# Performance work log

Measured on AMD Instinct MI355X. Metric: run time of the kernel, lower is better.

Reference implementation:

```python
"""One inference step (4 layers) of a parallel-gated hybrid decoder trunk.

Each layer: h = RMSNorm_pre(x); one combined input projection of h gives
  [q | k | v | attn gate | conv GLU a | conv GLU b | conv gate | merge gate A | merge gate C].
  Branch A: LongNet-style dilated causal attention, 12 heads of 64 in 3 head groups with
    (window, dilation) = (128,1), (512,4), (2048,16); each query gathers keys at distances
    0, d, 2d, ..., window; group outputs (paired head-slot-wise) are reweighted by their
    softmax denominators; partial rotary (theta 5e5) on the first 16 dims of every head;
    output * silu(attn gate) -> W_attn_out (768 -> D_MODEL).
  Branch C: Conformer conv module: GLU(a, b) -> causal depthwise conv (width 31) ->
    per-token LayerNorm over channels -> swish -> * silu(conv gate) -> W_conv_out (768 -> D_MODEL).
  merge = sigmoid(gA) * yA + sigmoid(gC) * yC; out = RMSNorm_post(merge @ W_out); x <- x + out.

Inputs:
  x_prompt (BATCH, SEQ, D_MODEL), positions 0..SEQ-1
  x_sample (DEC_BATCH, DEC_SEQ, D_MODEL), positions PAST_LEN..PAST_LEN+DEC_SEQ-1
  cache_k{g}, cache_v{g} (DEPTH, DEC_BATCH, min(W_g, PAST_LEN), 4, 64): last rows of rotated K / V
    of head group g (oldest first), g = 0,1,2 with W = 128, 512, 2048
  state_conv (DEPTH, DEC_BATCH, 30, 768): last 30 GLU outputs (depthwise conv inputs)
  weights stacked over DEPTH.
Output tuple:
  (y_prompt (BATCH, SEQ, D_MODEL), y_sample (DEC_BATCH, DEC_SEQ, D_MODEL),
   p_k0, p_v0, p_k1, p_v1, p_k2, p_v2  each (DEPTH, BATCH, min(W_g, SEQ), 4, 64),
   p_conv (DEPTH, BATCH, 30, 768),
   s_k0, s_v0, s_k1, s_v1, s_k2, s_v2  each (DEPTH, DEC_BATCH, min(W_g, PAST_LEN+DEC_SEQ), 4, 64),
   s_conv (DEPTH, DEC_BATCH, 30, 768))
"""
import functools
import jax, jax.numpy as jnp
from jax import lax
import numpy as np


D_MODEL = 1024
BATCH = 8
SEQ = 2048
DEPTH = 4
DEC_BATCH = 32
DEC_SEQ = 1
PAST_LEN = 8192

HEAD_DIM = 64
HEADS_PER_GROUP = 4
GROUPS = ((128, 1), (512, 4), (2048, 16))
N_GROUPS = len(GROUPS)
N_HEADS = HEADS_PER_GROUP * N_GROUPS
ATTN_WIDTH = N_HEADS * HEAD_DIM
CONV_WIDTH = (3 * D_MODEL) // 4
CONV_K = 31
ROT_DIM = HEAD_DIM // 4
ROPE_THETA = 500000.0
QBLK = 128
RMS_EPS = 1e-6
LN_EPS = 1e-5
IN_SIZES = (ATTN_WIDTH, ATTN_WIDTH, ATTN_WIDTH, ATTN_WIDTH,
            CONV_WIDTH, CONV_WIDTH, CONV_WIDTH, D_MODEL, D_MODEL)
IN_COLS = sum(IN_SIZES)


def rmsnorm(x, g):
    xf = x.astype(jnp.float32)
    y = xf * lax.rsqrt(jnp.mean(xf * xf, axis=-1, keepdims=True) + RMS_EPS)
    return (y * g.astype(jnp.float32)).astype(x.dtype)


def layernorm(x, g, b):
    xf = x.astype(jnp.float32)
    mu = jnp.mean(xf, axis=-1, keepdims=True)
    xc = xf - mu
    var = jnp.mean(xc * xc, axis=-1, keepdims=True)
    y = xc * lax.rsqrt(var + LN_EPS) * g.astype(jnp.float32) + b.astype(jnp.float32)
    return y.astype(x.dtype)


def partial_rope(x, pos):
    inv = jnp.power(jnp.float32(ROPE_THETA), -jnp.arange(0, ROT_DIM, 2, dtype=jnp.float32) / ROT_DIM)
    ang = pos.astype(jnp.float32)[:, None] * inv[None, :]
    cos = jnp.cos(ang)[None, :, None, :]
    sin = jnp.sin(ang)[None, :, None, :]
    xr = x[..., :ROT_DIM].astype(jnp.float32)
    x1, x2 = xr[..., :ROT_DIM // 2], xr[..., ROT_DIM // 2:]
    rot = jnp.concatenate([x1 * cos - x2 * sin, x2 * cos + x1 * sin], axis=-1)
    return jnp.concatenate([rot.astype(x.dtype), x[..., ROT_DIM:]], axis=-1)


def group_attend(q, k_ext, v_ext, key_idx, valid):
    kg = k_ext[:, key_idx]
    vg = v_ext[:, key_idx]
    s = jnp.einsum('bqhd,bqkhd->bhqk', q, kg).astype(jnp.float32) * (HEAD_DIM ** -0.5)
    s = jnp.where(valid[None, None], s, jnp.finfo(jnp.float32).min)
    m = jnp.max(s, axis=-1, keepdims=True)
    p = jnp.exp(s - m)
    den = jnp.sum(p, axis=-1, keepdims=True)
    o = jnp.einsum('bhqk,bqkhd->bqhd', p.astype(vg.dtype), vg).astype(jnp.float32)
    o = o / jnp.transpose(den, (0, 2, 1, 3))
    lse = (m + jnp.log(den))[..., 0]
    return o, lse


def combine_groups(outs, lses, dtype):
    alpha = jax.nn.softmax(jnp.stack(lses, axis=0), axis=0)
    parts = [o * jnp.transpose(alpha[g], (0, 2, 1))[..., None] for g, o in enumerate(outs)]
    y = jnp.concatenate(parts, axis=2)
    return y.reshape(y.shape[0], y.shape[1], ATTN_WIDTH).astype(dtype)


def attn_prompt(q, k, v):
    B, S = q.shape[0], q.shape[1]
    i = jnp.arange(QBLK)
    kps, vps, states_k, states_v = [], [], [], []
    for g, (W, d) in enumerate(GROUPS):
        hs = slice(g * HEADS_PER_GROUP, (g + 1) * HEADS_PER_GROUP)
        kg, vg = k[:, :, hs], v[:, :, hs]
        kps.append(jnp.pad(kg, ((0, 0), (W, 0), (0, 0), (0, 0))))
        vps.append(jnp.pad(vg, ((0, 0), (W, 0), (0, 0), (0, 0))))
        keep = min(W, S)
        states_k.append(kg[:, S - keep:])
        states_v.append(vg[:, S - keep:])

    def block(b):
        s0 = b * QBLK
        qb = lax.dynamic_slice_in_dim(q, s0, QBLK, axis=1)
        outs, lses = [], []
        for g, (W, d) in enumerate(GROUPS):
            hs = slice(g * HEADS_PER_GROUP, (g + 1) * HEADS_PER_GROUP)
            j = jnp.arange(W // d + 1)
            kb = lax.dynamic_slice_in_dim(kps[g], s0, W + QBLK, axis=1)
            vb = lax.dynamic_slice_in_dim(vps[g], s0, W + QBLK, axis=1)
            key_idx = W + i[:, None] - d * j[None, :]
            valid = (s0 + i[:, None] - d * j[None, :]) >= 0
            o, l = group_attend(qb[:, :, hs], kb, vb, key_idx, valid)
            outs.append(o)
            lses.append(l)
        return combine_groups(outs, lses, q.dtype)

    y = lax.map(block, jnp.arange(S // QBLK))
    y = jnp.transpose(y, (1, 0, 2, 3)).reshape(B, S, ATTN_WIDTH)
    return y, (states_k, states_v)


def attn_sample(q, k, v, caches_k, caches_v):
    T = q.shape[1]
    i = jnp.arange(T)
    outs, lses, states_k, states_v = [], [], [], []
    for g, (W, d) in enumerate(GROUPS):
        hs = slice(g * HEADS_PER_GROUP, (g + 1) * HEADS_PER_GROUP)
        ck, cv = caches_k[g], caches_v[g]
        L = ck.shape[1]
        ke = jnp.concatenate([ck.astype(k.dtype), k[:, :, hs]], axis=1)
        ve = jnp.concatenate([cv.astype(v.dtype), v[:, :, hs]], axis=1)
        j = jnp.arange(W // d + 1)
        key_idx = L + i[:, None] - d * j[None, :]
        valid = key_idx >= 0
        o, l = group_attend(q[:, :, hs], ke, ve, jnp.maximum(key_idx, 0), valid)
        outs.append(o)
        lses.append(l)
        keep = min(W, L + T)
        states_k.append(ke[:, L + T - keep:])
        states_v.append(ve[:, L + T - keep:])
    return combine_groups(outs, lses, q.dtype), (states_k, states_v)


def causal_dwconv(u_ext, w):
    C = u_ext.shape[-1]
    return lax.conv_general_dilated(u_ext, w[:, None, :].astype(u_ext.dtype), window_strides=(1,),
                                    padding='VALID', dimension_numbers=('NWC', 'WIO', 'NWC'),
                                    feature_group_count=C)


def conv_prompt(u, w):
    ext = jnp.pad(u, ((0, 0), (CONV_K - 1, 0), (0, 0)))
    return causal_dwconv(ext, w), u[:, u.shape[1] - (CONV_K - 1):]


def conv_sample(u, w, buf):
    ext = jnp.concatenate([buf.astype(u.dtype), u], axis=1)
    return causal_dwconv(ext, w), ext[:, ext.shape[1] - (CONV_K - 1):]


def trunk_layer(x, pos, attn_mixer, conv_mixer, w_in, w_ao, w_co, w_o, cw, ln_g, ln_b, g_pre, g_post):
    B, S = x.shape[0], x.shape[1]
    h = rmsnorm(x, g_pre)
    z = h @ w_in
    q, k, v, ga, ca, cb, gc, ma, mc = jnp.split(z, list(np.cumsum(IN_SIZES)[:-1]), axis=-1)
    q = partial_rope(q.reshape(B, S, N_HEADS, HEAD_DIM), pos)
    k = partial_rope(k.reshape(B, S, N_HEADS, HEAD_DIM), pos)
    v = v.reshape(B, S, N_HEADS, HEAD_DIM)
    a, kv_state = attn_mixer(q, k, v)
    ya = (a * jax.nn.silu(ga)) @ w_ao
    u = ca * jax.nn.sigmoid(cb)
    cdw, conv_state = conv_mixer(u, cw)
    yc = (jax.nn.silu(layernorm(cdw, ln_g, ln_b)) * jax.nn.silu(gc)) @ w_co
    merged = jax.nn.sigmoid(ma) * ya + jax.nn.sigmoid(mc) * yc
    out = rmsnorm(merged @ w_o, g_post)
    return x + out, kv_state, conv_state


def setup_inputs(seed: int = 0) -> dict:
    key = jax.random.key(seed)
    ks = jax.random.split(key, 20)
    f32 = jnp.float32
    d = {}
    d['x_prompt'] = jax.random.normal(ks[0], (BATCH, SEQ, D_MODEL), f32)
    d['x_sample'] = jax.random.normal(ks[1], (DEC_BATCH, DEC_SEQ, D_MODEL), f32)
    for g, (W, _) in enumerate(GROUPS):
        L = min(W, PAST_LEN)
        shp = (DEPTH, DEC_BATCH, L, HEADS_PER_GROUP, HEAD_DIM)
        d['cache_k%d' % g] = jax.random.normal(ks[2 + 2 * g], shp, f32)
        d['cache_v%d' % g] = jax.random.normal(ks[3 + 2 * g], shp, f32)
    d['state_conv'] = jax.random.normal(ks[8], (DEPTH, DEC_BATCH, CONV_K - 1, CONV_WIDTH), f32)
    d['w_in'] = jax.random.normal(ks[9], (DEPTH, D_MODEL, IN_COLS), f32) * D_MODEL ** -0.5
    d['w_attn_out'] = jax.random.normal(ks[10], (DEPTH, ATTN_WIDTH, D_MODEL), f32) * ATTN_WIDTH ** -0.5
    d['w_conv_out'] = jax.random.normal(ks[11], (DEPTH, CONV_WIDTH, D_MODEL), f32) * CONV_WIDTH ** -0.5
    d['w_out'] = jax.random.normal(ks[12], (DEPTH, D_MODEL, D_MODEL), f32) * D_MODEL ** -0.5
    d['conv_w'] = jax.random.normal(ks[13], (DEPTH, CONV_K, CONV_WIDTH), f32) * CONV_K ** -0.5
    d['conv_ln_g'] = 1.0 + 0.02 * jax.random.normal(ks[14], (DEPTH, CONV_WIDTH), f32)
    d['conv_ln_b'] = 0.02 * jax.random.normal(ks[15], (DEPTH, CONV_WIDTH), f32)
    d['norm_pre'] = 1.0 + 0.02 * jax.random.normal(ks[16], (DEPTH, D_MODEL), f32)
    d['norm_post'] = 1.0 + 0.02 * jax.random.normal(ks[17], (DEPTH, D_MODEL), f32)
    return d


def reference(x_prompt, x_sample, cache_k0, cache_v0, cache_k1, cache_v1, cache_k2, cache_v2,
              state_conv, w_in, w_attn_out, w_conv_out, w_out, conv_w, conv_ln_g, conv_ln_b,
              norm_pre, norm_post):
    pos_p = jnp.arange(x_prompt.shape[1], dtype=jnp.int32)
    pos_s = PAST_LEN + jnp.arange(x_sample.shape[1], dtype=jnp.int32)
    yp, ys = x_prompt, x_sample
    pk = [[] for _ in GROUPS]
    pv = [[] for _ in GROUPS]
    sk = [[] for _ in GROUPS]
    sv = [[] for _ in GROUPS]
    pc, sc = [], []
    for l in range(DEPTH):
        params = (w_in[l], w_attn_out[l], w_conv_out[l], w_out[l], conv_w[l],
                  conv_ln_g[l], conv_ln_b[l], norm_pre[l], norm_post[l])
        yp, (kst, vst), cst = trunk_layer(yp, pos_p, attn_prompt, conv_prompt, *params)
        for g in range(N_GROUPS):
            pk[g].append(kst[g])
            pv[g].append(vst[g])
        pc.append(cst)
        s_attn = functools.partial(attn_sample,
                                   caches_k=(cache_k0[l], cache_k1[l], cache_k2[l]),
                                   caches_v=(cache_v0[l], cache_v1[l], cache_v2[l]))
        s_conv = functools.partial(conv_sample, buf=state_conv[l])
        ys, (kst, vst), cst = trunk_layer(ys, pos_s, s_attn, s_conv, *params)
        for g in range(N_GROUPS):
            sk[g].append(kst[g])
            sv[g].append(vst[g])
        sc.append(cst)
    return (yp, ys,
            jnp.stack(pk[0]), jnp.stack(pv[0]), jnp.stack(pk[1]), jnp.stack(pv[1]),
            jnp.stack(pk[2]), jnp.stack(pv[2]), jnp.stack(pc),
            jnp.stack(sk[0]), jnp.stack(sv[0]), jnp.stack(sk[1]), jnp.stack(sv[1]),
            jnp.stack(sk[2]), jnp.stack(sv[2]), jnp.stack(sc))
```

## Files before the change

### kernel.hip

```cpp
#include <hip/hip_runtime.h>
#include <cstdio>
#include <cstdint>

#ifndef MK_N_LAUNCHES
#define MK_N_LAUNCHES 1
#endif

#define LAS __attribute__((address_space(3)))
#define GAS __attribute__((address_space(1)))
typedef unsigned short bf16_t;
typedef short bf16x8 __attribute__((ext_vector_type(8)));
typedef short s16x4 __attribute__((ext_vector_type(4)));
typedef float f32x4 __attribute__((ext_vector_type(4)));
typedef float f32x2 __attribute__((ext_vector_type(2)));
typedef float f32x16 __attribute__((ext_vector_type(16)));
typedef unsigned u32x4 __attribute__((ext_vector_type(4)));
typedef unsigned u32x2 __attribute__((ext_vector_type(2)));

constexpr int D_MODEL = 1024, BATCH = 8, SEQ = 2048, DEPTH = 4, DEC_BATCH = 32;
constexpr int MP = BATCH * SEQ;
constexpr int MR = MP + DEC_BATCH;
constexpr int MPAD = 16640;
constexpr int ZN = 7424;
constexpr int ZC_Q = 0, ZC_K = 768, ZC_V = 1536, ZC_GA = 2304, ZC_CA = 3072, ZC_CB = 3840, ZC_GC = 4608, ZC_MA = 5376, ZC_MC = 6400;
// ... 18 lines not shown
constexpr size_t O_END = O_SC + SZ_SC;
static_assert(O_END == 240697344ull, "output size");

constexpr size_t MiB = 1u << 20;
constexpr size_t WS_CTL = 0, CTL_ZERO_BYTES = 2 * MiB;
constexpr size_t WS_XB1 = 1 * MiB;
constexpr size_t WS_XB2 = WS_XB1 + (size_t)16384 * 4 * 8;
constexpr size_t WS_ROPE = 2 * MiB;
constexpr size_t WS_WIN = 3 * MiB;
constexpr size_t SZ_WIN1 = (size_t)ZN * 1024 * 2;
constexpr size_t WS_WAO = WS_WIN + 4 * SZ_WIN1;
constexpr size_t SZ_WAO1 = (size_t)1024 * 768 * 2;
constexpr size_t WS_WCO = WS_WAO + 4 * SZ_WAO1;
constexpr size_t WS_WO = WS_WCO + 4 * SZ_WAO1;
constexpr size_t SZ_WO1 = (size_t)1024 * 1024 * 2;
constexpr size_t WS_H = WS_WO + 4 * SZ_WO1;
constexpr size_t WS_Z = WS_H + (size_t)MPAD * 1024 * 2;
constexpr size_t WS_A2 = WS_Z + (size_t)MPAD * ZN * 2;
constexpr size_t WS_C2 = WS_A2 + (size_t)MPAD * 768 * 2;
constexpr size_t WS_MG = WS_C2 + (size_t)MPAD * 768 * 2;
constexpr size_t WS_R = WS_MG + (size_t)MPAD * 1024 * 2;
constexpr size_t WS_LSE = WS_R + (size_t)MPAD * 1024 * 4;
constexpr size_t WS_CWT = WS_LSE + (size_t)MPAD * 16 * 4;
constexpr size_t WS_RS = WS_CWT + (size_t)4 * 768 * 32 * 4;
constexpr size_t WS_END = WS_RS + (size_t)MP * 4;

constexpr int CW_BAR = 4096;
constexpr int CW_SVC = 8192;
constexpr int CW_RANK = 9216;
constexpr int CW_XL = 9728;
constexpr int CW_XC = 19456, CW_XP = 19968;
constexpr int CW_XA = 18432;
constexpr int CW_PAN1 = 10240, CW_PAN2 = 14336;
constexpr int NSVC = 24, NG1 = 232;

constexpr int RING_BYTES = 131072;
constexpr int LDSCTL_OFF = 150528;
constexpr int MISC_OFF = LDSCTL_OFF + 320;
constexpr int LDS_BYTES = LDSCTL_OFF + 1024;
constexpr int NWAVES = 8;

#define RLX_AGENT __ATOMIC_RELAXED, __HIP_MEMORY_SCOPE_AGENT
#define LDS_WAIT() asm volatile("s_waitcnt lgkmcnt(0)" ::: "memory")
#define VM_WAIT() asm volatile("s_waitcnt vmcnt(0)" ::: "memory")

__device__ __forceinline__ unsigned cvt_pk_bf16(float lo, float hi) { unsigned r; asm volatile("v_cvt_pk_bf16_f32 %0, %1, %2" : "=v"(r) : "v"(lo), "v"(hi)); return r; }
__device__ __forceinline__ void st_wt16(bf16_t* p, bf16_t v) { __hip_atomic_store(p, v, __ATOMIC_RELAXED, __HIP_MEMORY_SCOPE_AGENT); }
__device__ __forceinline__ void st_wt32(float* p, float v) { __hip_atomic_store((unsigned*)p, __float_as_uint(v), __ATOMIC_RELAXED, __HIP_MEMORY_SCOPE_AGENT); }
__device__ __forceinline__ void st_wt64(void* p, u32x2 v) { __hip_atomic_store((unsigned long long*)p, ((unsigned long long)v.y << 32) | v.x, __ATOMIC_RELAXED, __HIP_MEMORY_SCOPE_AGENT); }
__device__ __forceinline__ void st16f_wt(void* p, f32x4 v) { asm volatile("global_store_dwordx4 %0, %1, off sc1\n\ts_nop 1" :: "v"((GAS void*)p), "v"(v) : "memory"); }
__device__ __forceinline__ float bf_lo(unsigned u) { return __uint_as_float(u << 16); }
__device__ __forceinline__ float bf_hi(unsigned u) { return __uint_as_float(u & 0xffff0000u); }
__device__ __forceinline__ float bf1(bf16_t u) { return __uint_as_float(((unsigned)u) << 16); }
__device__ __forceinline__ float sigmoidf_(float x) { return __builtin_amdgcn_rcpf(1.0f + __expf(-x)); }
__device__ __forceinline__ float siluf_(float x) { return x * __builtin_amdgcn_rcpf(1.0f + __expf(-x)); }
__device__ __forceinline__ float wave_sum(float v) {
#pragma unroll
    for (int o = 1; o < 64; o <<= 1) v += __shfl_xor(v, o);
    return v;
}
__device__ __forceinline__ float wave_max(float v) {
#pragma unroll
    for (int o = 1; o < 64; o <<= 1) v = fmaxf(v, __shfl_xor(v, o));
    return v;
}

namespace pg8 {
constexpr int BM = 256, BK = 64, HALF = 128, HTB = HALF * BK * 2, STAGE_BYTES = 8 * HTB, NXCD = 8, WGM = 8;
__host__ __device__ __forceinline__ int lds_byte(int r, int c) { const int st = (r >> 4) * 2 + (c >> 5), rr = r & 15, cc = c & 31, ob = rr * 64 + cc * 2; return st * 1024 + (ob ^ (((ob >> 9) & 1) << 5)); }
__host__ __device__ __forceinline__ void stage_rc(int b, int& R, int& C) { const int st = b / 1024, sb = b % 1024, swz = sb ^ (((sb >> 9) & 1) << 5); R = (st >> 1) * 16 + swz / 64; C = (st & 1) * 32 + (swz % 64) / 2; }
__host__ __device__ __forceinline__ int perm32(int rho) { const int n = rho >> 4, i = rho & 15; return 8 * (i >> 2) + 4 * n + (i & 3); }

struct Unit { int pm, pn, which; };

struct Sched {
    int nM, nN, nwg, G, c, NW, wgm = WGM; bool rev = false;
    const char* A[2]; const char* B[2]; size_t tstep;
    __device__ void init(int M, int N, int K, int G_, int c_, int NW_, const void* A0, const void* B0, const void* A1, const void* B1) {
        nM = M / BM; nN = N / BM; nwg = nM * nN; G = G_; c = c_; NW = NW_; A[0] = (const char*)A0; A[1] = (const char*)A1; B[0] = (const char*)B0; B[1] = (const char*)B1; tstep = (size_t)BM * K * 2; }
    __device__ bool next(int i, Unit& u) const {
        const int it = (NW == 2) ? (i >> 1) : i;
        const long L = (long)it * G + c; if (L >= nwg) return false;
        int wgid = (int)L; { const int q = nwg / NXCD, r = nwg % NXCD, xcd = wgid % NXCD, off = wgid / NXCD; wgid = (xcd < r ? xcd * (q + 1) : r * (q + 1) + (xcd - r) * q) + off; }
        if (rev) {
            const int x2 = wgid / 232, w = wgid % 232; int g, tau;
            if (w < 174) { g = w >= 87; tau = w - 87 * g; } else { g = w >= 203; tau = w - 87 - 29 * g; }
            const int j = tau >> 2;
            u.pm = x2 * 8 + g * 4 + (tau & 3); u.pn = ((unsigned)(j - 8) < 12u) ? j + 1 : 28 - j; u.which = 0; return true;
        }
        const int nig = wgm * nN, gid = wgid / nig, fm = gid * wgm, gsz = (nM - fm) < wgm ? (nM - fm) : wgm;
        u.pm = fm + ((wgid % nig) % gsz); u.pn = (wgid % nig) / gsz; u.which = (NW == 2) ? (i & 1) : 0; return true;
    }
    __device__ __forceinline__ const char* abase(const Unit& u) const { return (u.which ? A[1] : A[0]) + (size_t)u.pm * tstep; }
    __device__ __forceinline__ const char* bbase(const Unit& u) const { return (u.which ? B[1] : B[0]) + (size_t)u.pn * tstep; }
};

template <class Epi, bool ALIGN_EPI = true>
__device__ __forceinline__ void gemm_phase(LAS unsigned char* lds, const int K, const Sched& S, const Epi& E, const int tid) {
    const int wid = __builtin_amdgcn_readfirstlane(tid >> 6), lane = tid & 63, wr = wid >> 2, wc = wid & 3, fr = lane & 15, fq = lane >> 4;
    const int nt = K / BK;
    unsigned voffA[2], voffB[2];
#pragma unroll
    for (int i = 0; i < 2; ++i) { int R, C; stage_rc(tid * 16 + i * 8192, R, C); const int Rb = Epi::PERM ? ((R & ~31) + perm32(R & 31)) : R;
        voffA[i] = (unsigned)(R * K + C) * 2u; voffB[i] = (unsigned)(Rb * K + C) * 2u; }
    const size_t kstep = (size_t)(BK * 2);
    const size_t hstep = (size_t)HALF * K * 2;
    const unsigned ldsw = (unsigned)wid * 1024u;
    const int aoff = lds_byte(wr * 64 + fr, fq * 8), boff = lds_byte(wc * 32 + fr, fq * 8);
#define PG8_SA(b, h) (((b) * 2 + (h)) * HTB)
#define PG8_SB(b, h) ((4 + (b) * 2 + (h)) * HTB)
#define PG8_STAGE(bufoff, gbase, voff) do { _Pragma("unroll") for (int _i = 0; _i < 2; ++_i) \
        __builtin_amdgcn_global_load_lds((const unsigned*)((const char*)(gbase) + (voff)[_i]), (LAS unsigned*)(lds + (bufoff) + ldsw + _i * 8192), 16, 0, 0); } while (0)
#define PG8_STAGEB(bufoff, gbase, voff) do { _Pragma("unroll") for (int _i = 0; _i < 2; ++_i) \
        __builtin_amdgcn_global_load_lds((const unsigned*)((const char*)(gbase) + (voff)[_i]), (LAS unsigned*)(lds + (bufoff) + ldsw + _i * 8192), 16, 0, Epi::B_NT ? 2 : 0); } while (0)
#define PG8_LDA(dst, b, h) do { _Pragma("unroll") for (int m = 0; m < 4; ++m) _Pragma("unroll") for (int k = 0; k < 2; ++k) dst[m][k] = *(const LAS bf16x8*)(lds + PG8_SA(b, h) + aoff + m * 2048 + k * 1024); } while (0)
#define PG8_LDB(dst, b, h) do { _Pragma("unroll") for (int n = 0; n < 2; ++n) _Pragma("unroll") for (int k = 0; k < 2; ++k) dst[n][k] = *(const LAS bf16x8*)(lds + PG8_SB(b, h) + boff + n * 2048 + k * 1024); } while (0)
#define PG8_MMA(ai, bj, At, Bt) do { __builtin_amdgcn_s_setprio(1); _Pragma("unroll") for (int m = 0; m < 4; ++m) _Pragma("unroll") for (int n = 0; n < 2; ++n) _Pragma("unroll") for (int k = 0; k < 2; ++k) \
        acc[ai][bj][m][n] = __builtin_amdgcn_mfma_f32_16x16x32_bf16(Bt[n][k], At[m][k], acc[ai][bj][m][n], 0, 0, 0); __builtin_amdgcn_s_setprio(0); } while (0)
#define PG8_WAIT_V(n) asm volatile("s_waitcnt vmcnt(" #n ")" ::: "memory")
#define PG8_WAIT_L(n) asm volatile("s_waitcnt lgkmcnt(" #n ")" ::: "memory")
#define PG8_BAR __builtin_amdgcn_s_barrier()
#define PG8_SCHED __builtin_amdgcn_sched_barrier(0)
    Unit cur, nxt; int ui = 0;
    if (!S.next(0, cur)) return;
    f32x4 acc[2][2][4][2];
#pragma unroll
    for (int a = 0; a < 2; ++a)
#pragma unroll
        for (int b = 0; b < 2; ++b)
#pragma unroll
            for (int m = 0; m < 4; ++m)
#pragma unroll
                for (int n = 0; n < 2; ++n) acc[a][b][m][n] = (f32x4){0.f, 0.f, 0.f, 0.f};
    bf16x8 At[4][2], B0[2][2], B1[2][2];
    const char* cA = S.abase(cur); const char* cB = S.bbase(cur);
    PG8_STAGEB(PG8_SB(0, 0), cB, voffB); PG8_STAGEB(PG8_SB(0, 1), cB + hstep, voffB);
    if constexpr (Epi::WAIT_A) E.pre_a(cur, tid);
    PG8_STAGE(PG8_SA(0, 0), cA, voffA); PG8_STAGE(PG8_SA(0, 1), cA + hstep, voffA);
    if (wr == 1) PG8_BAR;
    PG8_WAIT_V(2); PG8_BAR;
    PG8_STAGEB(PG8_SB(1, 0), cB + kstep, voffB); PG8_STAGE(PG8_SA(1, 0), cA + kstep, voffA); PG8_STAGEB(PG8_SB(1, 1), cB + hstep + kstep, voffB);
    PG8_WAIT_V(6); PG8_BAR;
    for (;;) {
        const bool has_next = S.next(ui + 1, nxt);
        const char* nA = has_next ? S.abase(nxt) : cA; const char* nB = has_next ? S.bbase(nxt) : cB;
        for (int t = 0; t < nt; t += 2) {
            if constexpr (Epi::WAIT_MID) { if (t == nt - 4 && cur.which == 0) E.mid_wait(tid); }
            const bool last = (t == nt - 2);
            const char* a1 = cA + (size_t)(t + 1) * kstep;
            const char* a2 = last ? nA : cA + (size_t)(t + 2) * kstep; const char* b2 = last ? nB : cB + (size_t)(t + 2) * kstep;
            const char* a3 = a2 + kstep; const char* b3 = b2 + kstep;
            PG8_LDB(B0, 0, 0); PG8_LDB(B1, 0, 1); PG8_SCHED; PG8_LDA(At, 0, 0); PG8_STAGE(PG8_SA(1, 1), a1 + hstep, voffA);
            PG8_WAIT_V(8); PG8_WAIT_L(0); PG8_BAR; PG8_MMA(0, 0, At, B0); PG8_MMA(0, 1, At, B1); PG8_BAR; PG8_SCHED;
            PG8_LDA(At, 0, 1); PG8_STAGEB(PG8_SB(0, 0), b2, voffB); PG8_STAGEB(PG8_SB(0, 1), b2 + hstep, voffB); PG8_STAGE(PG8_SA(0, 0), a2, voffA);
            PG8_WAIT_V(8); PG8_WAIT_L(0); PG8_BAR; PG8_MMA(1, 0, At, B0); PG8_MMA(1, 1, At, B1); PG8_BAR; PG8_SCHED;
            PG8_LDB(B0, 1, 0); PG8_LDB(B1, 1, 1); PG8_SCHED; PG8_LDA(At, 1, 0); PG8_STAGE(PG8_SA(0, 1), a2 + hstep, voffA);
            PG8_WAIT_V(8); PG8_WAIT_L(0); PG8_BAR; PG8_MMA(0, 0, At, B0); PG8_MMA(0, 1, At, B1); PG8_BAR; PG8_SCHED;
            PG8_LDA(At, 1, 1); PG8_STAGEB(PG8_SB(1, 0), b3, voffB); PG8_STAGEB(PG8_SB(1, 1), b3 + hstep, voffB); PG8_STAGE(PG8_SA(1, 0), a3, voffA);
            PG8_WAIT_V(8); PG8_WAIT_L(0); PG8_BAR; PG8_MMA(1, 0, At, B0); PG8_MMA(1, 1, At, B1); PG8_BAR; PG8_SCHED;
        }
        if constexpr (ALIGN_EPI) { if (wr == 0) PG8_BAR; }
        if constexpr (!Epi::AFTER_DRAIN) E(acc, cur, wr, wc, fr, fq, ui);
        if (!has_next) break;
        if (!Epi::keep_acc(cur)) {
#pragma unroll
        for (int a = 0; a < 2; ++a)
#pragma unroll
            for (int b = 0; b < 2; ++b)
#pragma unroll
                for (int m = 0; m < 4; ++m)
#pragma unroll
                    for (int n = 0; n < 2; ++n) acc[a][b][m][n] = (f32x4){0.f, 0.f, 0.f, 0.f};
        }
        cur = nxt; cA = nA; cB = nB; ++ui;
        if constexpr (ALIGN_EPI) { if (wr == 1) PG8_BAR; }
    }
    PG8_WAIT_V(0);
    if constexpr (!ALIGN_EPI) { if (wr == 0) PG8_BAR; }
    PG8_BAR;
    if constexpr (Epi::AFTER_DRAIN) E.fused(acc, cur, wr, wc, fr, fq, lds, tid);
#undef PG8_SA
#undef PG8_SB
#undef PG8_STAGE
#undef PG8_STAGEB
#undef PG8_LDA
#undef PG8_LDB
#undef PG8_MMA
#undef PG8_WAIT_V
#undef PG8_WAIT_L
#undef PG8_BAR
#undef PG8_SCHED
}
}

#define XB_TMO      128
#define XB_XCNT(j)  (256  + 64 * (j))
#define XB_XSUB(j)  (1280 + 64 * (j))
#define XB_XGEN(j)  (2304 + 64 * (j))
#define XB_TOP      3328
#define XB_TOPGEN   3392
#define XCD_BAR_WORDS 3456
#define XB_SPIN_CAP (1u << 20)
__device__ __forceinline__ unsigned xb_ld(unsigned* p)              { return __hip_atomic_load(p, __ATOMIC_RELAXED, __HIP_MEMORY_SCOPE_AGENT); }
__device__ __forceinline__ unsigned xb_add(unsigned* p, unsigned v) { return __hip_atomic_fetch_add(p, v, __ATOMIC_RELAXED, __HIP_MEMORY_SCOPE_AGENT); }
__device__ __forceinline__ unsigned xb_xcc_id() { return (unsigned)__builtin_amdgcn_s_getreg((3 << 11) | 20) & 0xFu; }
#define XB_SPIN(cond, bar) do { unsigned _sp = 0; while (cond) { __builtin_amdgcn_s_sleep(1); \
    if ((++_sp & 255u) == 0u) { if (xb_ld(&(bar)[XB_TMO])) break; if (_sp > XB_SPIN_CAP) { atomicAdd(&(bar)[XB_TMO], 1u); break; } } } } while (0)
struct XcdBarrier { unsigned* bar; unsigned x; volatile LAS unsigned* st; };
__device__ __forceinline__ XcdBarrier xcd_barrier_post(unsigned* bar, volatile LAS unsigned* st) {
    XcdBarrier b; b.bar = bar; b.x = xb_xcc_id(); b.st = st;
    if (threadIdx.x == 0) (void)xb_add(&bar[XB_XCNT(b.x)], 1u);
    return b;
}
__device__ __forceinline__ void xcd_barrier_complete(unsigned* bar, unsigned x, unsigned& nloc, unsigned& nx) {
    const unsigned G = gridDim.x * gridDim.y * gridDim.z;
    unsigned sum, cnt, mine, sp = 0u;
    for (;;) {
        sum = 0u; cnt = 0u; mine = 0u;
#pragma unroll
        for (unsigned j = 0; j < 16; ++j) { const unsigned c = xb_ld(&bar[XB_XCNT(j)]); sum += c; cnt += (c > 0u) ? 1u : 0u; mine = (j == x) ? c : mine; }
        if (sum == G) break;
        __builtin_amdgcn_s_sleep(1);
        if ((++sp & 255u) == 0u) { if (xb_ld(&bar[XB_TMO])) break; if (sp > XB_SPIN_CAP) { atomicAdd(&bar[XB_TMO], 1u); break; } }
    }
    nloc = mine > 0u ? mine : 1u; nx = cnt > 0u ? cnt : 1u;
}
__device__ __forceinline__ void xcd_barrier(const XcdBarrier& b) {
    asm volatile("s_waitcnt vmcnt(0)" ::: "memory");
    __syncthreads();
    if (threadIdx.x == 0) {
        unsigned* bar = b.bar;
        __builtin_amdgcn_s_waitcnt(0);
        unsigned nloc = b.st[0], nx = b.st[1];
        if (nloc == 0u) { xcd_barrier_complete(bar, b.x, nloc, nx); b.st[0] = nloc; b.st[1] = nx; }
        const unsigned old = xb_add(&bar[XB_XSUB(b.x)], 1u);
        const unsigned gen = old / nloc;
        if (old + 1u == (gen + 1u) * nloc) {
            __builtin_amdgcn_fence(__ATOMIC_RELEASE, "agent");
            asm volatile("s_waitcnt vmcnt(0)" ::: "memory");
            const unsigned og = xb_add(&bar[XB_TOP], 1u);
            const unsigned tg = og / nx;
            if (og + 1u == (tg + 1u) * nx) xb_add(&bar[XB_TOPGEN], 1u);
            else XB_SPIN(xb_ld(&bar[XB_TOPGEN]) == tg, bar);
            __builtin_amdgcn_fence(__ATOMIC_ACQUIRE, "agent");
            xb_add(&bar[XB_XGEN(b.x)], 1u);
            asm volatile("s_waitcnt vmcnt(0)" ::: "memory");
        } else {
            XB_SPIN(xb_ld(&bar[XB_XGEN(b.x)]) == gen, bar);
            __builtin_amdgcn_fence(__ATOMIC_ACQUIRE, "agent");
            asm volatile("s_waitcnt vmcnt(0)" ::: "memory");
        }
    }
    __syncthreads();
}

__device__ __forceinline__ void xl_barrier(unsigned* ctr, unsigned target) {
    asm volatile("s_waitcnt vmcnt(0)" ::: "memory");
    __syncthreads();
    if (threadIdx.x == 0) {
        xb_add(ctr, 1u);
        unsigned sp = 0; while (xb_ld(ctr) < target) { __builtin_amdgcn_s_sleep(1); if (++sp > (1u << 22)) break; }
        __builtin_amdgcn_fence(__ATOMIC_ACQUIRE, "agent");
        asm volatile("s_waitcnt vmcnt(0)" ::: "memory");
    }
    __syncthreads();
}

struct Args { const float* in[18]; float* out; unsigned char* ws; int ph_lo, ph_hi, li, pad; };

struct Ctx {
    LAS unsigned char* lds;
    int tid, lane, wave, G, vcu, xcc, rank, vb;
    const float* const* in;
    float* out; unsigned char* ws;
};

constexpr int NPIECES = 43008;
struct Piece { const f32x4* s4; f32x4* d4; size_t n4, base; int W; };
__device__ __forceinline__ Piece piece_of(const float* const* in, float* out, int p, int lane) {
    const size_t v = (size_t)p * 1024; int t; size_t off;
    if (v < 1048576u) { t = 0; off = 0; } else if (v < 2097152u) { t = 1; off = 1048576u; } else if (v < 6291456u) { t = 2; off = 2097152u; } else if (v < 10485760u) { t = 3; off = 6291456u; }
    else if (v < 27262976u) { t = 4; off = 10485760u; } else { t = 5; off = 27262976u; }
    Piece P; P.W = 128 << (2 * (t >> 1)); P.n4 = (size_t)DEPTH * DEC_BATCH * P.W * 64;
    const size_t doff = t == 0 ? O_SK0 : t == 1 ? O_SV0 : t == 2 ? O_SK1 : t == 3 ? O_SV1 : t == 4 ? O_SK2 : O_SV2;
    P.s4 = (const f32x4*)in[2 + t]; P.d4 = (f32x4*)(out + doff); P.base = v - off + lane; return P;
}
#define PC_LOAD(R, P, U0, U1) _Pragma("unroll") for (int u_ = (U0); u_ < (U1); ++u_) { const size_t i_ = (P).base + 64 * u_; R[u_] = __builtin_nontemporal_load(&(P).s4[i_ + 64 < (P).n4 ? i_ + 64 : i_]); } __builtin_amdgcn_sched_barrier(0);
#define PC_STORE(R, P, U0, U1) _Pragma("unroll") for (int u_ = (U0); u_ < (U1); ++u_) { const size_t i_ = (P).base + 64 * u_; const int within_ = (int)((i_ >> 6) & (size_t)((P).W - 1)); if (within_ < (P).W - 1) __builtin_nontemporal_store(R[u_], &(P).d4[i_]); }

struct Epi1 {
    static constexpr bool PERM = true, AFTER_DRAIN = false, B_NT = false, WAIT_A = false, WAIT_MID = false;
    static __device__ __forceinline__ bool keep_acc(const pg8::Unit&) { return false; }
    bf16_t* Z; const float* rope; float* out; int layer; const float* const* in; int cslot, cwg;
    __device__ __forceinline__ void operator()(f32x4 (&acc)[2][2][4][2], const pg8::Unit& u, int wr, int wc, int fr, int fq, int ui) const {
        const int ck = ui;
        const int pid = (ck < 6) ? ((cslot + ck) * NG1 + cwg) * 8 + (wr * 4 + wc) : NPIECES;
        const bool havep = pid < NPIECES;
        Piece CP = piece_of(in, out, havep ? pid : 0, fq * 16 + fr); f32x4 cpr[16];
        if (havep) { PC_LOAD(cpr, CP, 0, 8) }
        __builtin_amdgcn_sched_barrier(0);
        const int pn = u.pn;
        const int row0 = u.pm * 256 + wr * 64 + fr;
        const int colw = wc * 32 + 8 * fq;
        const bool is_rope = (pn < 6) && ((wc & 1) == 0);
        const float qs = (pn < 3) ? QSCALE : 1.0f;
        const bool is_kv = (pn >= 3) && (pn < 9);
        const bool is_glu = (pn >= 12) && (pn < 18);
        const int g = is_kv ? (pn - 3) % 3 : 0; const bool isv = pn >= 6;
        const int Wg = 128 << (2 * g);
        size_t pbase, sbase;
        { const size_t pk[3] = {O_PK0, O_PK1, O_PK2}, pv[3] = {O_PV0, O_PV1, O_PV2}, sk[3] = {O_SK0, O_SK1, O_SK2}, sv[3] = {O_SV0, O_SV1, O_SV2};
          pbase = isv ? pv[g] : pk[g]; sbase = isv ? sv[g] : sk[g]; }
        const float sgn = (fq == 0) ? -1.0f : 1.0f;
#pragma unroll
        for (int ai = 0; ai < 2; ++ai)
#pragma unroll
            for (int m = 0; m < 4; ++m) {
                if (ai == 1 && m == 0) { __builtin_amdgcn_sched_barrier(0); if (havep) { PC_LOAD(cpr, CP, 8, 16) } }
                const int r = row0 + ai * 128 + m * 16;
                f32x4 cs0, cs1, sn0, sn1;
                if (is_rope) {
                    const int pidx = (r < MP) ? (r & 2047) : 2048;
                    const f32x4* rp = (const f32x4*)(rope + (size_t)pidx * 16);
                    cs0 = rp[0]; cs1 = rp[1]; sn0 = rp[2]; sn1 = rp[3];
                }
                float* st_dst = nullptr;
                if (is_kv) {
                    if (r < MP) { const int b = r >> 11, s = r & 2047; if (s >= 2048 - Wg) st_dst = out + pbase + ((size_t)((layer * 8 + b) * Wg + (s - (2048 - Wg)))) * 256 + colw; }
                    else if (r < MR) { const int b = r - MP; st_dst = out + sbase + ((size_t)((layer * 32 + b) * Wg + (Wg - 1))) * 256 + colw; }
                }
                bf16_t* zrow = Z + (size_t)r * ZN + pn * 256 + colw;
                if (is_glu) {
                    const f32x4 a0 = acc[ai][0][m][0], a1 = acc[ai][0][m][1], b0 = acc[ai][1][m][0], b1 = acc[ai][1][m][1];
                    f32x4 u0, u1;
#pragma unroll
                    for (int e = 0; e < 4; ++e) { u0[e] = a0[e] * sigmoidf_(b0[e]); u1[e] = a1[e] * sigmoidf_(b1[e]); }
                    u32x4 w; w.x = cvt_pk_bf16(u0[0], u0[1]); w.y = cvt_pk_bf16(u0[2], u0[3]); w.z = cvt_pk_bf16(u1[0], u1[1]); w.w = cvt_pk_bf16(u1[2], u1[3]);
                    *(u32x4*)zrow = w;
                    const int s = r & 2047;
                    if (s >= 2018) { float* pc = out + O_PC + ((size_t)((layer * 8 + (r >> 11)) * 30 + (s - 2018))) * 768 + (pn - 12) * 128 + colw; __builtin_nontemporal_store(u0, (f32x4*)pc); __builtin_nontemporal_store(u1, (f32x4*)(pc + 4)); }
                    continue;
                }
#pragma unroll
                for (int bj = 0; bj < 2; ++bj) {
                    f32x4 v0 = acc[ai][bj][m][0], v1 = acc[ai][bj][m][1];
                    if (is_rope) {
                        f32x4 p0, p1;
#pragma unroll
                        for (int e = 0; e < 4; ++e) { p0[e] = __shfl_xor(v0[e], 16); p1[e] = __shfl_xor(v1[e], 16); }
                        if (fq < 2) { v0 = v0 * cs0 + (p0 * sn0) * sgn; v1 = v1 * cs1 + (p1 * sn1) * sgn; }
                    }
                    v0 = v0 * qs; v1 = v1 * qs;
                    if (st_dst) { __builtin_nontemporal_store(v0, (f32x4*)(st_dst + bj * 128)); __builtin_nontemporal_store(v1, (f32x4*)(st_dst + bj * 128 + 4)); }
                    u32x4 w; w.x = cvt_pk_bf16(v0[0], v0[1]); w.y = cvt_pk_bf16(v0[2], v0[3]); w.z = cvt_pk_bf16(v1[0], v1[1]); w.w = cvt_pk_bf16(v1[2], v1[3]);
                    *(u32x4*)(zrow + bj * 128) = w;
                }
            }
        __builtin_amdgcn_sched_barrier(0);
        if (havep) { PC_STORE(cpr, CP, 0, 16) }
    }
};

struct Epi2 {
    static constexpr bool PERM = true, AFTER_DRAIN = false, B_NT = false, WAIT_A = true, WAIT_MID = true;
    static __device__ __forceinline__ bool keep_acc(const pg8::Unit& u) { return u.which == 0; }
    const bf16_t* Z; bf16_t* MG; unsigned* xc; unsigned* xp; unsigned xtarget;
    __device__ __forceinline__ void wait_ctr(const unsigned* ctr, int tid) const {
        if (tid == 0) { unsigned sp = 0; while (xb_ld((unsigned*)ctr) < xtarget) { __builtin_amdgcn_s_sleep(1); if (++sp > (1u << 22)) break; }
            __builtin_amdgcn_fence(__ATOMIC_ACQUIRE, "agent"); }
        __builtin_amdgcn_s_barrier();
    }
    __device__ __forceinline__ void pre_a(const pg8::Unit&, int tid) const { wait_ctr(xc, tid); }
    __device__ __forceinline__ void mid_wait(int tid) const { wait_ctr(xp, tid); }
    __device__ __forceinline__ void operator()(f32x4 (&acc)[2][2][4][2], const pg8::Unit& u, int wr, int wc, int fr, int fq, int ui) const {
        const int row0 = u.pm * 256 + wr * 64 + fr, col0 = u.pn * 256 + wc * 32 + 8 * fq;
#pragma unroll
        for (int ai = 0; ai < 2; ++ai) {
            u32x4 gc_[4][2], ga_[4][2];
#pragma unroll
// ... 742 lines not shown
    __syncthreads();
#pragma unroll
    for (int q = 0; q < 2; ++q) { const int r = 2 * X.wave + q; float sa0 = 0.f, sc0 = 0.f, sa1 = 0.f, sc1 = 0.f;
#pragma unroll
        for (int w = 0; w < 8; ++w) { sa0 += red[((0 * 8 + w) * 16 + r) * 64 + X.lane]; sc0 += red[((1 * 8 + w) * 16 + r) * 64 + X.lane]; sa1 += red[((2 * 8 + w) * 16 + r) * 64 + X.lane]; sc1 += red[((3 * 8 + w) * 16 + r) * 64 + X.lane]; }
        const size_t m = (size_t)MP + crow(r, hi);
        const float v0 = sigmoidf_(bf1(gma[q][0])) * sa0 + sigmoidf_(bf1(gmc[q][0])) * sc0, v1 = sigmoidf_(bf1(gma[q][1])) * sa1 + sigmoidf_(bf1(gmc[q][1])) * sc1;
        st_wt16(MG + m * 1024 + cb0 * 32 + r32, (bf16_t)(cvt_pk_bf16(v0, 0.f) & 0xffffu));
        if (cb1 != cb0) st_wt16(MG + m * 1024 + cb1 * 32 + r32, (bf16_t)(cvt_pk_bf16(v1, 0.f) & 0xffffu)); }
    __syncthreads();
}
__device__ __forceinline__ void svc_gemm3(Ctx& X, int layer, int sv) {
    float* R = (float*)(X.ws + WS_R);
    const int r32 = X.lane & 31, hi = X.lane >> 5;
    LAS float* red = (LAS float*)X.lds;
    const int cb0 = sv, cb1 = (sv + NSVC < 32) ? sv + NSVC : sv;
    const bf16_t* Wo = (const bf16_t*)(X.ws + WS_WO + layer * SZ_WO1);
    f32x16 r0 = {}, r1 = {};
    skinny_part2<1024, 128>((const bf16_t*)(X.ws + WS_MG) + (size_t)MP * 1024, 1024, Wo + (size_t)cb0 * 32 * 1024, Wo + (size_t)cb1 * 32 * 1024, X.wave, X.lane, r0, r1);
#pragma unroll
    for (int r = 0; r < 16; ++r) { red[((0 * 8 + X.wave) * 16 + r) * 64 + X.lane] = r0[r]; red[((1 * 8 + X.wave) * 16 + r) * 64 + X.lane] = r1[r]; }
    __syncthreads();
#pragma unroll
    for (int q = 0; q < 2; ++q) { const int r = 2 * X.wave + q; float s0 = 0.f, s1 = 0.f;
#pragma unroll
        for (int w = 0; w < 8; ++w) { s0 += red[((0 * 8 + w) * 16 + r) * 64 + X.lane]; s1 += red[((1 * 8 + w) * 16 + r) * 64 + X.lane]; }
        st_wt32(R + ((size_t)MP + crow(r, hi)) * 1024 + cb0 * 32 + r32, s0);
        if (cb1 != cb0) st_wt32(R + ((size_t)MP + crow(r, hi)) * 1024 + cb1 * 32 + r32, s1); }
    __syncthreads();
}
__device__ __forceinline__ void service_layer(Ctx& X, int layer) {
    const int sv = X.vb - NG1, sw = sv * 8 + X.wave;
    const unsigned e0 = (unsigned)layer * 5u * NSVC;
    const bf16_t* Z = (const bf16_t*)(X.ws + WS_Z); bf16_t* A2 = (bf16_t*)(X.ws + WS_A2); bf16_t* C2 = (bf16_t*)(X.ws + WS_C2);
    svc_gemm1(X, layer, sw);
    svc_barrier(X, e0 + 1u * NSVC);
    if (sw < 128) attn_sample_unit3(Z, X.in, A2, layer, sw, X.lds + X.wave * 12288, X.lane);
    __syncthreads();
    conv_sample_pair(X, Z, C2, layer, sv);
    svc_barrier(X, e0 + 2u * NSVC);
    svc_gemm2(X, layer, sv);
    svc_barrier(X, e0 + 3u * NSVC);
    svc_gemm3(X, layer, sv);
    svc_barrier(X, e0 + 4u * NSVC);
    if (sw < DEC_BATCH) p5_row<true>(X, layer, MP + sw);
    svc_barrier(X, e0 + 5u * NSVC);
}

constexpr int N_PHASES = 1 + 4 * DEPTH;
__global__ void __launch_bounds__(NWAVES * 64, 2) hybrid_fwd(Args args) {
    extern __shared__ __attribute__((aligned(16))) unsigned char lds_raw[];
    Ctx X;
    X.lds = (LAS unsigned char*)lds_raw;
    X.tid = threadIdx.x; X.lane = X.tid & 63; X.wave = __builtin_amdgcn_readfirstlane(X.tid >> 6);
    X.G = gridDim.x;
    X.in = args.in; X.out = args.out; X.ws = args.ws;
    volatile LAS unsigned* MISC = (volatile LAS unsigned*)(X.lds + MISC_OFF);
    for (int u = X.tid; u < (LDS_BYTES - LDSCTL_OFF) / 4; u += NWAVES * 64) ((LAS unsigned*)(X.lds + LDSCTL_OFF))[u] = 0u;
    __syncthreads();
    {
        const unsigned x = xb_xcc_id() & 7u;
        if (X.tid == 0) MISC[16] = xb_add((unsigned*)(X.ws + WS_CTL) + CW_RANK + 64 * x, 1u) & 31u;
        __syncthreads();
        X.xcc = (int)x; X.rank = __builtin_amdgcn_readfirstlane((int)MISC[16]); X.vb = X.rank * 8 + X.xcc; X.vcu = X.xcc * 32 + X.rank;
    }
    const int xcc0 = X.xcc, rank0 = X.rank;
    unsigned* barw = (unsigned*)(X.ws + WS_CTL) + CW_BAR;
    XcdBarrier bar; bar.bar = barw; bar.x = 0; bar.st = nullptr;
    bar = xcd_barrier_post(barw, MISC + 8);
    const int wave0 = X.wave;

    unsigned nxl = 0;
    for (int ph = 0; ph < N_PHASES; ++ph) {
        { GAS unsigned char* w_ = (GAS unsigned char*)args.ws; GAS float* o_ = (GAS float*)args.out; asm volatile("" : "+s"(w_), "+s"(o_)); X.ws = (unsigned char*)w_; X.out = (float*)o_;
          int wv_ = wave0, ln_; asm volatile("" : "+s"(wv_)); asm volatile("v_mbcnt_lo_u32_b32 %0, -1, 0\n\tv_mbcnt_hi_u32_b32 %0, -1, %0" : "=v"(ln_));
          X.tid = wv_ * 64 + ln_; X.lane = ln_; X.wave = wv_;
          int x_ = xcc0, r_ = rank0; asm volatile("" : "+s"(x_), "+s"(r_)); X.xcc = x_; X.rank = r_; X.vb = r_ * 8 + x_; X.vcu = x_ * 32 + r_; }
        if (ph == 0) { p0_prep(X); }
        else {
            const int layer = (ph - 1) / 4, sub = (ph - 1) % 4;
            if (sub == 0) {
                if (X.vb < NG1) {
                    pg8::Sched S; S.init(MP, ZN, 1024, NG1, X.vb, 1, X.ws + WS_H, X.ws + WS_WIN + layer * SZ_WIN1, nullptr, nullptr); S.wgm = 4; S.rev = true;
                    Epi1 E{(bf16_t*)(X.ws + WS_Z), (const float*)(X.ws + WS_ROPE), X.out, layer, X.in, layer * 6, X.vb};
                    pg8::gemm_phase<Epi1, true>(X.lds, 1024, S, E, X.tid);
                } else {
                    service_layer(X, layer);
                }
            } else if (sub == 1) {
                p2_mix(X, layer);
            } else if (sub == 2) {
                pg8::Sched S; S.init(MP, 1024, 768, X.G, X.vb, 2, X.ws + WS_C2, X.ws + WS_WCO + layer * SZ_WAO1, X.ws + WS_A2, X.ws + WS_WAO + layer * SZ_WAO1);
                Epi2 E{(const bf16_t*)(X.ws + WS_Z), (bf16_t*)(X.ws + WS_MG), (unsigned*)(X.ws + WS_CTL) + CW_XC + 64 * X.xcc, (unsigned*)(X.ws + WS_CTL) + CW_XP + 64 * X.xcc, 32u * (unsigned)(layer + 1)};
                pg8::gemm_phase<Epi2, true>(X.lds, 768, S, E, X.tid);
                if (X.tid == 0) xb_add((unsigned*)(X.ws + WS_CTL) + CW_PAN1 + 64 * (8 * X.xcc + (X.rank & 7)), 1u);
            } else if (sub == 3) {
                pg8::Sched S; S.init(MP, 1024, 1024, X.G, X.vb, 1, X.ws + WS_MG, X.ws + WS_WO + layer * SZ_WO1, nullptr, nullptr);
                Epi3F<false> E{X.in[0], X.out, (bf16_t*)(X.ws + WS_H), X.in[17] + (size_t)layer * 1024, X.in[16] + (size_t)(layer + 1 < DEPTH ? layer + 1 : 0) * 1024,
                    (float*)(X.ws + WS_XB1), (float*)(X.ws + WS_XB2), (unsigned*)(X.ws + WS_CTL) + CW_PAN1, (unsigned*)(X.ws + WS_CTL) + CW_PAN2, 4u * (unsigned)(layer + 1), layer + 1 == DEPTH, X.in[16] + (size_t)layer * 1024, (float*)(X.ws + WS_RS)};
                pg8::gemm_phase<Epi3F<false>, false>(X.lds, 1024, S, E, X.tid);
            }
        }
        if (ph + 1 < N_PHASES) {
            if (ph == 0) xcd_barrier(bar);
            else if ((ph - 1) % 4 == 0 || (ph - 1) % 4 == 3) { ++nxl; xl_barrier((unsigned*)(X.ws + WS_CTL) + CW_XL + 64 * X.xcc, 32u * nxl); }
        }
    }
}

extern "C" void kernel_launch(void* const* d_in, const int* in_sizes, int n_in, void* d_out, int out_size, void* d_ws, size_t ws_size, hipStream_t stream) {
    static int grid = 0;
    if (grid == 0) {
        if (n_in != 18 || (size_t)out_size != O_END || ws_size < WS_END) { fprintf(stderr, "kernel_launch: unexpected shapes: n_in %d out %d ws %zu (need %zu)\n", n_in, out_size, ws_size, (size_t)WS_END); grid = -1; return; }
        int dev = 0, cus = 0;
        if (hipGetDevice(&dev) != hipSuccess || hipDeviceGetAttribute(&cus, hipDeviceAttributeMultiprocessorCount, dev) != hipSuccess) { grid = -1; return; }
        if (hipFuncSetAttribute((const void*)hybrid_fwd, hipFuncAttributeMaxDynamicSharedMemorySize, LDS_BYTES) != hipSuccess) { fprintf(stderr, "kernel_launch: hipFuncSetAttribute failed\n"); grid = -1; return; }
        int per_cu = 0;
        if (hipOccupancyMaxActiveBlocksPerMultiprocessor(&per_cu, (const void*)hybrid_fwd, NWAVES * 64, LDS_BYTES) != hipSuccess || per_cu < 1) fprintf(stderr, "kernel_launch: occupancy query reports %d\n", per_cu);
        (void)hipGetLastError();
        grid = cus;
        if (grid != NG1 + NSVC) { fprintf(stderr, "kernel_launch: built for %d CUs, device has %d\n", NG1 + NSVC, cus); grid = -1; return; }
    }
    if (grid < 0) return;
    (void)hipMemsetAsync((char*)d_ws + WS_CTL, 0, CTL_ZERO_BYTES, stream);
    Args a{};
    for (int i = 0; i < 18; ++i) a.in[i] = (const float*)d_in[i];
    a.out = (float*)d_out; a.ws = (unsigned char*)d_ws;
    a.ph_lo = 0; a.ph_hi = N_PHASES; a.li = 0;
    hipLaunchKernelGGL(hybrid_fwd, dim3(grid), dim3(NWAVES * 64), LDS_BYTES, stream, a);
}
```

Before: 1.850 ms.

## Split cross-XCD barrier into arrive/wait and fill the gap with cache copies

```diff
diff --git a/kernel.hip b/kernel.hip
--- a/kernel.hip
+++ b/kernel.hip
@@ -124,14 +124,8 @@
         const int it = (NW == 2) ? (i >> 1) : i;
         const long L = (long)it * G + c; if (L >= nwg) return false;
         int wgid = (int)L; { const int q = nwg / NXCD, r = nwg % NXCD, xcd = wgid % NXCD, off = wgid / NXCD; wgid = (xcd < r ? xcd * (q + 1) : r * (q + 1) + (xcd - r) * q) + off; }
-        if (rev) {
-            const int x2 = wgid / 232, w = wgid % 232; int g, tau;
-            if (w < 174) { g = w >= 87; tau = w - 87 * g; } else { g = w >= 203; tau = w - 87 - 29 * g; }
-            const int j = tau >> 2;
-            u.pm = x2 * 8 + g * 4 + (tau & 3); u.pn = ((unsigned)(j - 8) < 12u) ? j + 1 : 28 - j; u.which = 0; return true;
-        }
         const int nig = wgm * nN, gid = wgid / nig, fm = gid * wgm, gsz = (nM - fm) < wgm ? (nM - fm) : wgm;
-        u.pm = fm + ((wgid % nig) % gsz); u.pn = (wgid % nig) / gsz; u.which = (NW == 2) ? (i & 1) : 0; return true;
+        u.pm = fm + ((wgid % nig) % gsz); u.pn = (wgid % nig) / gsz; if (rev) u.pn = nN - 1 - u.pn; u.which = (NW == 2) ? (i & 1) : 0; return true;
     }
     __device__ __forceinline__ const char* abase(const Unit& u) const { return (u.which ? A[1] : A[0]) + (size_t)u.pm * tstep; }
     __device__ __forceinline__ const char* bbase(const Unit& u) const { return (u.which ? B[1] : B[0]) + (size_t)u.pn * tstep; }
@@ -296,6 +290,19 @@
     __syncthreads();
 }
 
+__device__ __forceinline__ void xl_arrive(unsigned* ctr) {
+    asm volatile("s_waitcnt vmcnt(0)" ::: "memory");
+    __syncthreads();
+    if (threadIdx.x == 0) xb_add(ctr, 1u);
+}
+__device__ __forceinline__ void xl_wait(unsigned* ctr, unsigned target) {
+    if (threadIdx.x == 0) {
+        unsigned sp = 0; while (xb_ld(ctr) < target) { __builtin_amdgcn_s_sleep(1); if (++sp > (1u << 22)) break; }
+        __builtin_amdgcn_fence(__ATOMIC_ACQUIRE, "agent");
+        asm volatile("s_waitcnt vmcnt(0)" ::: "memory");
+    }
+    __syncthreads();
+}
 __device__ __forceinline__ void xl_barrier(unsigned* ctr, unsigned target) {
     asm volatile("s_waitcnt vmcnt(0)" ::: "memory");
     __syncthreads();
@@ -318,6 +325,7 @@
 };
 
 constexpr int NPIECES = 43008;
+constexpr int NBSLOT = 7, NBND = NBSLOT * 256 * 8;
 struct Piece { const f32x4* s4; f32x4* d4; size_t n4, base; int W; };
 __device__ __forceinline__ Piece piece_of(const float* const* in, float* out, int p, int lane) {
     const size_t v = (size_t)p * 1024; int t; size_t off;
@@ -335,8 +343,8 @@
     static __device__ __forceinline__ bool keep_acc(const pg8::Unit&) { return false; }
     bf16_t* Z; const float* rope; float* out; int layer; const float* const* in; int cslot, cwg;
     __device__ __forceinline__ void operator()(f32x4 (&acc)[2][2][4][2], const pg8::Unit& u, int wr, int wc, int fr, int fq, int ui) const {
-        const int ck = ui;
-        const int pid = (ck < 6) ? ((cslot + ck) * NG1 + cwg) * 8 + (wr * 4 + wc) : NPIECES;
+        const int ck = (ui & 2) ? 4 : (ui & 1) + 2 * (ui >> 2);
+        const int pid = (ck < 4) ? NBND + ((cslot + ck) * NG1 + cwg) * 8 + (wr * 4 + wc) : NPIECES;
         const bool havep = pid < NPIECES;
         Piece CP = piece_of(in, out, havep ? pid : 0, fq * 16 + fr); f32x4 cpr[16];
         if (havep) { PC_LOAD(cpr, CP, 0, 8) }
@@ -1245,7 +1253,7 @@
             if (sub == 0) {
                 if (X.vb < NG1) {
                     pg8::Sched S; S.init(MP, ZN, 1024, NG1, X.vb, 1, X.ws + WS_H, X.ws + WS_WIN + layer * SZ_WIN1, nullptr, nullptr); S.wgm = 4; S.rev = true;
-                    Epi1 E{(bf16_t*)(X.ws + WS_Z), (const float*)(X.ws + WS_ROPE), X.out, layer, X.in, layer * 6, X.vb};
+                    Epi1 E{(bf16_t*)(X.ws + WS_Z), (const float*)(X.ws + WS_ROPE), X.out, layer, X.in, layer * 4, X.vb};
                     pg8::gemm_phase<Epi1, true>(X.lds, 1024, S, E, X.tid);
                 } else {
                     service_layer(X, layer);
@@ -1266,7 +1274,13 @@
         }
         if (ph + 1 < N_PHASES) {
             if (ph == 0) xcd_barrier(bar);
-            else if ((ph - 1) % 4 == 0 || (ph - 1) % 4 == 3) { ++nxl; xl_barrier((unsigned*)(X.ws + WS_CTL) + CW_XL + 64 * X.xcc, 32u * nxl); }
+            else if ((ph - 1) % 4 == 0 || (ph - 1) % 4 == 3) {
+                ++nxl; unsigned* xl = (unsigned*)(X.ws + WS_CTL) + CW_XL + 64 * X.xcc;
+                xl_arrive(xl);
+                { const int bslot = 2 * ((ph - 1) / 4) + ((ph - 1) % 4 == 3 ? 1 : 0); const int pid = (bslot * 256 + X.vb) * 8 + X.wave;
+                  const Piece CP = piece_of(X.in, X.out, pid, X.lane); f32x4 cpr[16]; PC_LOAD(cpr, CP, 0, 16) PC_STORE(cpr, CP, 0, 16) }
+                xl_wait(xl, 32u * nxl);
+            }
         }
     }
 }
```

Result: no change. 1.824 ms, median of 2 (-1.4%).
